# Performance work log

Hardware: AMD Instinct MI355X
Metric: run time of the kernel (lower is better)

## Reference

```python
import math
import jax, jax.numpy as jnp
from jax import lax

D_MODEL = 1024
BATCH = 32
SEQ = 256
DEPTH = 2
DEC_BATCH = 2
DEC_SEQ = 2048
PAST_LEN = 512

GRID_W = 64
N_AH_LAYERS = (DEPTH + 1) // 2
N_ML_LAYERS = DEPTH // 2
A_HEADS = 4
A_KV_HEADS = 2
A_GROUP = A_HEADS // A_KV_HEADS
A_HEAD_DIM = 128
A_Q = A_HEADS * A_HEAD_DIM
A_KV = A_KV_HEADS * A_HEAD_DIM
Q_BLOCK = 128
ROPE_THETA = 10000.0
HY_CH = D_MODEL // 2
HY_BANDS = 8
HY_EMB = 1 + 2 * HY_BANDS
HY_W = 64
HY_TARGET = 1e-2
HY_FAST_PCT = 0.3
HY_SLOW_PCT = 1.5
HY_MAX_DECAY = math.log(HY_TARGET) / HY_FAST_PCT
HY_MIN_DECAY = math.log(HY_TARGET) / HY_SLOW_PCT
AH_IN = A_Q + 2 * A_KV + 3 * HY_CH
AH_OUT = A_Q + HY_CH
ML_HEADS = 8
ML_HEAD_DIM = D_MODEL // ML_HEADS
ML_W = ML_HEADS * ML_HEAD_DIM
ML_IN = 4 * ML_W + 4 * ML_HEADS
ML_CHUNK = 64
D_FF = 2816
NORM_EPS = 1e-6
NEG_BIG = -1e30


def rms_norm(x, g):
    xf = x.astype(jnp.float32)
    y = xf * lax.rsqrt(jnp.mean(xf * xf, axis=-1, keepdims=True) + NORM_EPS)
    return (y * g.astype(jnp.float32)).astype(x.dtype)


def modulate(x, g, shift, scale):
    return rms_norm(x, g) * (1.0 + scale) + shift


def dwconv3(x, w, b):
    L = x.shape[1]
    xp = jnp.pad(x, ((0, 0), (1, 1), (0, 0)))
    return xp[:, :L] * w[0] + xp[:, 1:L + 1] * w[1] + xp[:, 2:] * w[2] + b


def axial_rope(L):
    rows = L // GRID_W
    row = jnp.repeat(jnp.arange(rows, dtype=jnp.float32), GRID_W)
    col = jnp.tile(jnp.arange(GRID_W, dtype=jnp.float32), rows)
    n_freq = A_HEAD_DIM // 4
    inv = ROPE_THETA ** (-jnp.arange(n_freq, dtype=jnp.float32) / n_freq)
    ang = jnp.concatenate([row[:, None] * inv, col[:, None] * inv], axis=-1)
    return jnp.cos(ang), jnp.sin(ang)


def apply_rope(x, cos, sin):
    half = x.shape[-1] // 2
    xf = x.astype(jnp.float32)
    x1, x2 = xf[..., :half], xf[..., half:]
    c, s = cos[None, :, None, :], sin[None, :, None, :]
    return jnp.concatenate([x1 * c - x2 * s, x1 * s + x2 * c], axis=-1).astype(x.dtype)


def block_attention(q, k, v):
    B, Lq = q.shape[0], q.shape[1]
    nb = Lq // Q_BLOCK
    qb = q.astype(jnp.float32).reshape(B, nb, Q_BLOCK, A_KV_HEADS, A_GROUP, A_HEAD_DIM)
    qb = jnp.moveaxis(qb, 1, 0)
    kf, vf = k.astype(jnp.float32), v.astype(jnp.float32)
    scale = A_HEAD_DIM ** -0.5

    def one_block(qi):
        s = jnp.einsum('bqkgd,bskd->bkgqs', qi, kf) * scale
        p = jax.nn.softmax(s, axis=-1)
        return jnp.einsum('bkgqs,bskd->bqkgd', p, vf)

    o = lax.map(one_block, qb)
    return jnp.moveaxis(o, 0, 1).reshape(B, Lq, A_Q).astype(q.dtype)


def hyena_filters(L, w1, b1, w2, b2, w3, b3, sin_freq):
    t = jnp.linspace(0.0, 1.0, L, dtype=jnp.float32)
    bands = jnp.arange(1, HY_BANDS + 1, dtype=jnp.float32)
    ang = 2.0 * jnp.pi * t[:, None] * bands
    z = jnp.concatenate([t[:, None], jnp.cos(ang), jnp.sin(ang)], axis=-1)
    h = jnp.sin(sin_freq[0] * (z @ w1 + b1))
    h = jnp.sin(sin_freq[1] * (h @ w2 + b2))
    filt = (h @ w3 + b3).astype(jnp.float32)
    deltas = jnp.abs(jnp.linspace(HY_MIN_DECAY, HY_MAX_DECAY, HY_CH, dtype=jnp.float32))
    window = jnp.exp(-t[:, None] * deltas)
    filt = filt.reshape(L, 2, HY_CH) * window[:, None, :]
    return filt[:, 0], filt[:, 1]


def long_conv(v, h):
    L = v.shape[1]
    n = 2 * L
    V = jnp.fft.rfft(v, n=n, axis=1)
    Hf = jnp.fft.rfft(h, n=n, axis=0)
    return jnp.fft.irfft(V * Hf[None], n=n, axis=1)[:, :L]


def hyena_mixer(u, conv_w, conv_b, w1, b1, w2, b2, w3, b3, sin_freq, skip):
    L = u.shape[1]
    uc = dwconv3(u, conv_w, conv_b)
    x0, x1, v = uc[..., :HY_CH], uc[..., HY_CH:2 * HY_CH], uc[..., 2 * HY_CH:]
    v = (v * x1).astype(jnp.float32)
    h_f, h_b = hyena_filters(L, w1, b1, w2, b2, w3, b3, sin_freq)
    y = long_conv(v, h_f) + jnp.flip(long_conv(jnp.flip(v, axis=1), h_b), axis=1) + skip * v
    return (y * x0).astype(u.dtype)


def attn_hyena_mixer(x, lat, w_in, w_out, q_norm, k_norm, hy):
    B, L, _ = x.shape
    proj = x @ w_in
    q = rms_norm(proj[..., :A_Q].reshape(B, L, A_HEADS, A_HEAD_DIM), q_norm)
    k = rms_norm(proj[..., A_Q:A_Q + A_KV].reshape(B, L, A_KV_HEADS, A_HEAD_DIM), k_norm)
    v = proj[..., A_Q + A_KV:A_Q + 2 * A_KV].reshape(B, L, A_KV_HEADS, A_HEAD_DIM)
    u = proj[..., A_Q + 2 * A_KV:]
    if lat is None:
        k_all, v_all = k, v
    else:
        (cos, sin), ctx_k, ctx_v = lat
        q = apply_rope(q, cos, sin)
        k_all = jnp.concatenate([apply_rope(k, cos, sin), ctx_k.astype(k.dtype)], axis=1)
        v_all = jnp.concatenate([v, ctx_v.astype(v.dtype)], axis=1)
    attn = block_attention(q, k_all, v_all)
    hyo = hyena_mixer(u, *hy)
    out = jnp.concatenate([attn, hyo], axis=-1) @ w_out
    return out, k, v


def mlstm_chunked(q, k, v, ig, fg, C0, n0, m0):
    B, H, L, dh = q.shape
    nc = L // ML_CHUNK

    def chunks(a):
        return jnp.moveaxis(a.reshape(B, H, nc, ML_CHUNK, *a.shape[3:]), 2, 0)

    lower = jnp.tril(jnp.ones((ML_CHUNK, ML_CHUNK), dtype=bool))

    def step(carry, inp):
        C, n, m = carry
        qc, kc, vc, ic, lfc = inp
        b = jnp.cumsum(lfc, axis=-1)
        dmat = jnp.where(lower, b[..., :, None] - b[..., None, :] + ic[..., None, :], NEG_BIG)
        inter = b + m[..., None]
        mt = jnp.maximum(inter, jnp.max(dmat, axis=-1))
        w_intra = jnp.exp(dmat - mt[..., None])
        w_inter = jnp.exp(inter - mt)
        s = jnp.einsum('bhtd,bhsd->bhts', qc, kc) * w_intra
        num = w_inter[..., None] * jnp.einsum('bhvk,bhtk->bhtv', C, qc) + jnp.einsum('bhts,bhsv->bhtv', s, vc)
        den = w_inter * jnp.einsum('bhk,bhtk->bht', n, qc) + jnp.sum(s, axis=-1)
        h = num / jnp.maximum(jnp.abs(den), jnp.exp(-mt))[..., None]
        m_new = mt[..., -1]
        w_state = jnp.exp(b[..., -1] + m - m_new)
        w_tok = jnp.exp(b[..., -1:] - b + ic - m_new[..., None])
        C_new = w_state[..., None, None] * C + jnp.einsum('bhs,bhsv,bhsk->bhvk', w_tok, vc, kc)
        n_new = w_state[..., None] * n + jnp.einsum('bhs,bhsk->bhk', w_tok, kc)
        return (C_new, n_new, m_new), h

    (C, n, m), h = lax.scan(step, (C0, n0, m0),
                            (chunks(q), chunks(k), chunks(v), chunks(ig), chunks(jax.nn.log_sigmoid(fg))))
    h = jnp.moveaxis(h, 0, 2).reshape(B, H, L, dh)
    return h, (C, n, m)


def mlstm_mixer(x, C0, n0, m0, w_in, b_gates, conv_w, conv_b, head_norm, w_out):
    B, L, _ = x.shape
    proj = x @ w_in
    qk = jax.nn.silu(dwconv3(proj[..., :2 * ML_W], conv_w, conv_b))
    v = proj[..., 2 * ML_W:3 * ML_W]
    o = proj[..., 3 * ML_W:4 * ML_W]
    gates = (proj[..., 4 * ML_W:] + b_gates).astype(jnp.float32)
    gates = gates.reshape(B, L, 4, ML_HEADS).transpose(2, 0, 3, 1)

    def heads(a):
        return a.reshape(B, L, ML_HEADS, ML_HEAD_DIM).transpose(0, 2, 1, 3).astype(jnp.float32)

    q = heads(qk[..., :ML_W])
    k = heads(qk[..., ML_W:]) * (ML_HEAD_DIM ** -0.5)
    vh = heads(v)
    C0, n0, m0 = C0.astype(jnp.float32), n0.astype(jnp.float32), m0.astype(jnp.float32)
    h_f, (Cf, nf, mf) = mlstm_chunked(q, k, vh, gates[0], gates[2], C0[:, 0], n0[:, 0], m0[:, 0])

    def rev(a):
        return jnp.flip(a, axis=2)

    h_b, (Cb, nb, mb) = mlstm_chunked(rev(q), rev(k), rev(vh), rev(gates[1]), rev(gates[3]),
                                      C0[:, 1], n0[:, 1], m0[:, 1])
    h = (h_f + rev(h_b)).transpose(0, 2, 1, 3)
    h = rms_norm(h, head_norm.reshape(ML_HEADS, ML_HEAD_DIM)).reshape(B, L, ML_W).astype(x.dtype)
    out = (h * jax.nn.sigmoid(o)) @ w_out
    state = (jnp.stack([Cf, Cb], axis=1), jnp.stack([nf, nb], axis=1), jnp.stack([mf, mb], axis=1))
    return out, state


def conv_ffn(x, w_up, conv_w, conv_b, w_down):
    h = dwconv3(x @ w_up, conv_w, conv_b)
    return (jax.nn.gelu(h[..., :D_FF], approximate=False) * h[..., D_FF:]) @ w_down


def setup_inputs(seed: int = 0) -> dict:
    key = jax.random.key(seed)
    keys = iter(jax.random.split(key, 64))

    def nrm(shape, scale):
        return scale * jax.random.normal(next(keys), shape, jnp.float32)

    def gain(shape):
        return 1.0 + nrm(shape, 0.05)

    LA, LM = N_AH_LAYERS, N_ML_LAYERS
    inp = {}
    inp['x_prompt'] = nrm((BATCH, SEQ, D_MODEL), 1.0)
    inp['x_sample'] = nrm((DEC_BATCH, DEC_SEQ, D_MODEL), 1.0)
    inp['cache_attn_k'] = nrm((DEC_BATCH, LA, PAST_LEN, A_KV_HEADS, A_HEAD_DIM), 1.0)
    inp['cache_attn_v'] = nrm((DEC_BATCH, LA, PAST_LEN, A_KV_HEADS, A_HEAD_DIM), 1.0)
    inp['state_mlstm_C'] = nrm((DEC_BATCH, LM, 2, ML_HEADS, ML_HEAD_DIM, ML_HEAD_DIM), 0.3)
    inp['state_mlstm_n'] = nrm((DEC_BATCH, LM, 2, ML_HEADS, ML_HEAD_DIM), 0.3)
    inp['state_mlstm_m'] = jax.random.uniform(next(keys), (DEC_BATCH, LM, 2, ML_HEADS), jnp.float32, 0.0, 3.0)
    inp['c'] = nrm((DEC_BATCH, D_MODEL), 1.0)
    inp['c_ctx'] = nrm((D_MODEL,), 1.0)
    inp['w_mod'] = nrm((DEPTH, D_MODEL, 6 * D_MODEL), 0.5 * D_MODEL ** -0.5)
    inp['b_mod'] = nrm((DEPTH, 6 * D_MODEL), 0.1)
    inp['norm_mix_pre'] = gain((DEPTH, D_MODEL))
    inp['norm_mix_post'] = gain((DEPTH, D_MODEL))
    inp['norm_ffn_pre'] = gain((DEPTH, D_MODEL))
    inp['norm_ffn_post'] = gain((DEPTH, D_MODEL))
# ... rest of the reference not shown
```

## Files before the change

### kernel.hip

```cpp
#include <hip/hip_runtime.h>
#include <hip/hip_cooperative_groups.h>
#include <cstdio>
#include <cstdint>
namespace cg = cooperative_groups;

typedef unsigned short bf16_t;
typedef short bf16x8 __attribute__((ext_vector_type(8)));
typedef short s16x4 __attribute__((ext_vector_type(4)));
typedef float f32x4 __attribute__((ext_vector_type(4)));
typedef float f32x8 __attribute__((ext_vector_type(8)));
typedef float f32x16 __attribute__((ext_vector_type(16)));
typedef unsigned u32x4 __attribute__((ext_vector_type(4)));
typedef unsigned u32x2 __attribute__((ext_vector_type(2)));

constexpr int T_TOK = 12288, TPR = 8192;
constexpr int LDS_BYTES = 131072;
constexpr int NPH = 40;

constexpr size_t OFF_WIN0 = 0, OFF_WOUT0 = 5242880, OFF_WUP0 = 7340032, OFF_WUP1 = 18874368, OFF_WDN0 = 30408704,
                 OFF_WDN1 = 36175872, OFF_WIN1 = 41943040, OFF_WOUT1 = 50855936, OFF_MOD = 52953088, OFF_P = 53100544,
                 OFF_G = 191512576, WS_END = 260718592;
constexpr size_t P_QA = 62914560, P_KA = 75497472, P_VA = 82313216, P_X0 = 89128960;
constexpr size_t P_GT = 100663296, P_A2 = 102236160;
constexpr size_t G_VV = 25165824, G_HB = 25165824;
// ... 190 lines not shown
    if (HAS_A) {
      float ss = 0.f;
#pragma unroll
      for (int j = 0; j < 4; ++j) ss += x[j].x * x[j].x + x[j].y * x[j].y + x[j].z * x[j].z + x[j].w * x[j].w;
      ss = wave_sum(ss); const float rs = rsqrtf(ss * (1.f / 1024.f) + 1e-6f);
#pragma unroll
      for (int j = 0; j < 4; ++j) {
        float4 pg = *(const float4*)(preg + j * 256 + lane * 4);
        float4 sh = *(const float4*)(ms + shift_m * 1024 + j * 256 + lane * 4);
        float4 sc = *(const float4*)(ms + (shift_m + 1) * 1024 + j * 256 + lane * 4);
        float y0 = x[j].x * rs * pg.x * (1.f + sc.x) + sh.x, y1 = x[j].y * rs * pg.y * (1.f + sc.y) + sh.y;
        float y2 = x[j].z * rs * pg.z * (1.f + sc.z) + sh.z, y3 = x[j].w * rs * pg.w * (1.f + sc.w) + sh.w;
        u32x2 w = {cvtpk(y0, y1), cvtpk(y2, y3)};
        *(u32x2*)(A + (long)row * 1024 + j * 256 + lane * 4) = w;
      }
    }
  }
}

constexpr int BM = 256, BK = 64, HALF = 128, WGM = 8, HT = HALF * BK;
__device__ __forceinline__ int lds_byte(int r, int c) {
  int st = (r >> 4) * 2 + (c >> 5), rr = r & 15, cc = c & 31, ob = rr * 64 + cc * 2;
  return st * 1024 + (ob ^ (((ob >> 9) & 1) << 5));
}
__device__ __forceinline__ void stage_rc(int b, int& R, int& C) {
  int st = b / 1024, sb = b % 1024, swz = sb ^ (((sb >> 9) & 1) << 5);
  R = (st >> 1) * 16 + swz / 64; C = (st & 1) * 32 + (swz % 64) / 2;
}

template <int MODE, int LDC>
__device__ __forceinline__ void gemm_phase(const int wv, const bf16_t* __restrict__ A, const bf16_t* __restrict__ Bt, int N, int K,
                                           void* Cout, float* GT) {
  const int tidx = ltid(wv);
  extern __shared__ __attribute__((aligned(16))) char shm_raw[];
  bf16_t* shm = (bf16_t*)shm_raw;
#define SA(b, h) (shm + ((b) * 2 + (h)) * HT)
#define SB(b, h) (shm + (4 + (b) * 2 + (h)) * HT)
#define STAGE(P, BASE, br, kt) do { const bf16_t* _gb = (BASE) + ((long)(br) * K + (long)(kt) * BK); \
    __builtin_amdgcn_global_load_lds((const unsigned*)(_gb + soff0), (unsigned*)((char*)(P) + sl0), 16, 0, 0); \
    __builtin_amdgcn_global_load_lds((const unsigned*)(_gb + soff1), (unsigned*)((char*)(P) + sl0 + 8192), 16, 0, 0); } while (0)
#define LDA(dst, b, h) _Pragma("unroll") for (int m = 0; m < 4; ++m) _Pragma("unroll") for (int k = 0; k < 2; ++k) \
    dst[m][k] = *reinterpret_cast<const bf16x8*>((char*)SA(b, h) + lds_byte(wr * 64 + m * 16 + fr, k * 32 + fq * 8))
#define LDB(dst, b, h) _Pragma("unroll") for (int n = 0; n < 2; ++n) _Pragma("unroll") for (int k = 0; k < 2; ++k) \
    dst[n][k] = *reinterpret_cast<const bf16x8*>((char*)SB(b, h) + lds_byte(wc * 32 + n * 16 + fr, k * 32 + fq * 8))
#define MMA(ai, bj, At, Bt_) do { __builtin_amdgcn_s_setprio(1); \
    _Pragma("unroll") for (int m = 0; m < 4; ++m) _Pragma("unroll") for (int n = 0; n < 2; ++n) _Pragma("unroll") for (int k = 0; k < 2; ++k) \
      acc[ai][bj][m][n] = __builtin_amdgcn_mfma_f32_16x16x32_bf16(At[m][k], Bt_[n][k], acc[ai][bj][m][n], 0, 0, 0); \
    __builtin_amdgcn_s_setprio(0); } while (0)
#define WAIT_V(n) asm volatile("s_waitcnt vmcnt(" #n ")" ::: "memory")
#define WAIT_L(n) asm volatile("s_waitcnt lgkmcnt(" #n ")" ::: "memory")
#define BAR __builtin_amdgcn_s_barrier()
#define SCHED __builtin_amdgcn_sched_barrier(0)
  const int nM = T_TOK / BM, nN = N / BM, nwg = nM * nN;
  const int wid = wv, lane = tidx & 63, wr = wid >> 2, wc = wid & 3, fr = lane & 15, fq = lane >> 4;
  const int nt = K / BK;
  unsigned soff0, soff1; const int sl0 = tidx * 16;
  { int _r, _c; stage_rc(sl0, _r, _c); soff0 = (unsigned)(_r * K + _c); stage_rc(sl0 + 8192, _r, _c); soff1 = (unsigned)(_r * K + _c); }
  for (int tile = blockIdx.x; tile < nwg; tile += gridDim.x) {
    int wgt = tile;
    { const int q = nwg / 8, r = nwg % 8, xcd = wgt % 8, off = wgt / 8;
      wgt = (xcd < r ? xcd * (q + 1) : r * (q + 1) + (xcd - r) * q) + off; }
    const int nig = WGM * nN, gid = wgt / nig, fm = gid * WGM, gsz = min(nM - fm, WGM);
    const int pm = fm + ((wgt % nig) % gsz), pn = (wgt % nig) / gsz, brow = pm * BM, bcol = pn * BM;
    f32x4 acc[2][2][4][2] = {};
    bf16x8 At[4][2], B0[2][2], B1[2][2];
    STAGE(SB(0, 0), Bt, bcol, 0); STAGE(SA(0, 0), A, brow, 0);
    STAGE(SB(0, 1), Bt, bcol + HALF, 0); STAGE(SA(0, 1), A, brow + HALF, 0);
    if (wr == 1) BAR;
    WAIT_V(4); BAR;
    STAGE(SB(1, 0), Bt, bcol, 1); STAGE(SA(1, 0), A, brow, 1); STAGE(SB(1, 1), Bt, bcol + HALF, 1);
    WAIT_V(6); BAR;
    for (int t = 0; t < nt - 2; t += 2) {
      LDB(B0, 0, 0); SCHED; LDA(At, 0, 0); STAGE(SA(1, 1), A, brow + HALF, t + 1);
      WAIT_L(8); BAR; WAIT_L(0); MMA(0, 0, At, B0); BAR; SCHED;
      LDB(B1, 0, 1); STAGE(SB(0, 0), Bt, bcol, t + 2);
      BAR; WAIT_L(0); MMA(0, 1, At, B1); BAR;
      LDA(At, 0, 1); STAGE(SA(0, 0), A, brow, t + 2);
      BAR; WAIT_L(0); MMA(1, 0, At, B0); BAR; SCHED;
      STAGE(SB(0, 1), Bt, bcol + HALF, t + 2);
      WAIT_V(6); BAR; MMA(1, 1, At, B1); BAR;
      LDB(B0, 1, 0); SCHED; LDA(At, 1, 0); STAGE(SA(0, 1), A, brow + HALF, t + 2);
      WAIT_L(8); BAR; WAIT_L(0); MMA(0, 0, At, B0); BAR; SCHED;
      LDB(B1, 1, 1); STAGE(SB(1, 0), Bt, bcol, t + 3);
      BAR; WAIT_L(0); MMA(0, 1, At, B1); BAR;
      LDA(At, 1, 1); STAGE(SA(1, 0), A, brow, t + 3);
      BAR; WAIT_L(0); MMA(1, 0, At, B0); BAR; SCHED;
      STAGE(SB(1, 1), Bt, bcol + HALF, t + 3);
      WAIT_V(6); BAR; MMA(1, 1, At, B1); BAR;
    }
    { LDB(B0, 0, 0); LDA(At, 0, 0); STAGE(SA(1, 1), A, brow + HALF, nt - 1);
      BAR; WAIT_L(0); MMA(0, 0, At, B0); BAR;
      LDB(B1, 0, 1); BAR; WAIT_L(0); MMA(0, 1, At, B1); BAR;
      LDA(At, 0, 1); WAIT_V(4); BAR; WAIT_L(0); MMA(1, 0, At, B0); MMA(1, 1, At, B1); BAR; }
    { LDB(B0, 1, 0); LDA(At, 1, 0); WAIT_V(2); BAR; WAIT_L(0); MMA(0, 0, At, B0); BAR;
      LDB(B1, 1, 1); WAIT_V(0); BAR; WAIT_L(0); MMA(0, 1, At, B1); BAR;
      LDA(At, 1, 1); BAR; WAIT_L(0); MMA(1, 0, At, B0); MMA(1, 1, At, B1); BAR; }
    if (wr == 0) BAR;
    {
      const int le = llane();
      const int fr = le & 15, fq = le >> 4;
      const long base = (long)(brow + wr * 64) * LDC + bcol + wc * 32 + (unsigned)(fq * 4 * LDC + fr);
      if (MODE == 0 || (MODE == 2 && pn < 16)) {
        bf16_t* cp = (bf16_t*)Cout + base;
#pragma unroll
        for (int ai = 0; ai < 2; ++ai)
#pragma unroll
          for (int m = 0; m < 4; ++m)
#pragma unroll
            for (int j = 0; j < 4; ++j) {
              bf16_t* rp = cp + (ai * HALF + m * 16 + j) * LDC;
#pragma unroll
              for (int bj = 0; bj < 2; ++bj)
#pragma unroll
                for (int n = 0; n < 2; ++n) rp[bj * HALF + n * 16] = f2bf(acc[ai][bj][m][n][j]);
            }
      } else if (MODE == 1) {
        float* cp = (float*)Cout + base;
#pragma unroll
        for (int ai = 0; ai < 2; ++ai)
#pragma unroll
          for (int m = 0; m < 4; ++m)
#pragma unroll
            for (int j = 0; j < 4; ++j) {
              float* rp = cp + (ai * HALF + m * 16 + j) * LDC;
#pragma unroll
              for (int bj = 0; bj < 2; ++bj)
#pragma unroll
                for (int n = 0; n < 2; ++n) rp[bj * HALF + n * 16] = acc[ai][bj][m][n][j];
            }
      } else {
        if (wc == 0) {
          float* gp = GT + (long)(brow + wr * 64) * 32 + (unsigned)(fq * 4 * 32 + fr);
#pragma unroll
          for (int ai = 0; ai < 2; ++ai)
#pragma unroll
            for (int m = 0; m < 4; ++m)
#pragma unroll
              for (int j = 0; j < 4; ++j)
#pragma unroll
                for (int n = 0; n < 2; ++n) gp[(ai * HALF + m * 16 + j) * 32 + n * 16] = acc[ai][0][m][n][j];
        }
      }
    }
    __syncthreads();
  }
#undef SA
#undef SB
#undef STAGE
#undef LDA
#undef LDB
#undef MMA
}

__device__ __forceinline__ void post_inproj0(const int wv, const Params& p, const int zq, const bf16_t* __restrict__ P0, bf16_t* __restrict__ QA, bf16_t* __restrict__ KA,
                                             bf16_t* __restrict__ VA, float* __restrict__ VV, bf16_t* __restrict__ X0) {
  const int tidx = ltid(wv);
  const int wid = wv, lane = tidx & 63;
  const float* qn = p.in[zq + 21]; const float* kn = p.in[zq + 22]; const float* cw = p.in[zq + 23]; const float* cb = p.in[zq + 24];
  float* outK = p.out + O_K; float* outV = p.out + O_V;
  for (int i = blockIdx.x * 512 + tidx; i < 2 * 512 * 256 / 4; i += gridDim.x * 512) {
    int e = i * 4; int b = e / (512 * 256), rem = e % (512 * 256);
    float4 kk = *(const float4*)(p.in[zq + 2] + e); float4 vv = *(const float4*)(p.in[zq + 3] + e);
    long d = (long)(8192 + b * 2560 + 2048) * 256 + rem;
    u32x2 wk = {cvtpk(kk.x, kk.y), cvtpk(kk.z, kk.w)}; u32x2 wv = {cvtpk(vv.x, vv.y), cvtpk(vv.z, vv.w)};
    *(u32x2*)(KA + d) = wk; *(u32x2*)(VA + d) = wv;
  }
  const int fi = lane & 31;
  const float inv = exp2f(-(float)fi * (13.287712379549449f / 32.f));
  for (int row = blockIdx.x * 8 + wid; row < T_TOK; row += gridDim.x * 8) {
    const bool samp = row >= TPR;
    const int L = samp ? 2048 : 256;
    const int tl = samp ? (row - TPR) % 2048 : row % 256;
    const long krow = samp ? (long)(8192 + ((row - TPR) / 2048) * 2560 + tl) : (long)row;
    const bf16_t* base = P0 + (long)row * 2560;
    float cs = 1.f, sn = 0.f;
    if (samp) { float pos = (lane < 32) ? (float)(tl / 64) : (float)(tl % 64); float ang = pos * inv; cs = cosf(ang); sn = sinf(ang); }
#pragma unroll
    for (int hh = 0; hh < 6; ++hh) {
      float x1 = bf2f(base[hh * 128 + lane]), x2 = bf2f(base[hh * 128 + 64 + lane]);
      float ss = wave_sum(x1 * x1 + x2 * x2);
      float rs = rsqrtf(ss * (1.f / 128.f) + 1e-6f);
      const float* gw = hh < 4 ? qn : kn;
      float y1 = x1 * rs * gw[lane], y2 = x2 * rs * gw[64 + lane];
      if (hh >= 4 && !samp) { outK[(long)row * 256 + (hh - 4) * 128 + lane] = y1; outK[(long)row * 256 + (hh - 4) * 128 + 64 + lane] = y2; }
      float o1 = y1 * cs - y2 * sn, o2 = y1 * sn + y2 * cs;
      if (hh < 4) { QA[(long)row * 512 + hh * 128 + lane] = f2bf(o1); QA[(long)row * 512 + hh * 128 + 64 + lane] = f2bf(o2); }
      else { KA[krow * 256 + (hh - 4) * 128 + lane] = f2bf(o1); KA[krow * 256 + (hh - 4) * 128 + 64 + lane] = f2bf(o2); }
    }
    {
      u32x2 w = *(const u32x2*)(base + 768 + lane * 4);
      *(u32x2*)(VA + krow * 256 + lane * 4) = w;
      if (!samp) { float4 f = make_float4(bflo(w[0]), bfhi(w[0]), bflo(w[1]), bfhi(w[1])); *(float4*)(outV + (long)row * 256 + lane * 4) = f; }
    }
    {
      const int c8 = lane * 8;
      float uc[3][8];
#pragma unroll
      for (int g = 0; g < 3; ++g) {
        const int col = g * 512 + c8;
        float um[8], u0[8], up[8];
        u32x4 z4 = {0u, 0u, 0u, 0u};
        u32x4 wm = (tl > 0) ? *(const u32x4*)(base - 2560 + 1024 + col) : z4;
        u32x4 w0 = *(const u32x4*)(base + 1024 + col);
        u32x4 wp = (tl < L - 1) ? *(const u32x4*)(base + 2560 + 1024 + col) : z4;
        unpack8(wm, um); unpack8(w0, u0); unpack8(wp, up);
#pragma unroll
        for (int e = 0; e < 8; ++e)
          uc[g][e] = cw[col + e] * um[e] + cw[1536 + col + e] * u0[e] + cw[3072 + col + e] * up[e] + cb[col + e];
      }
      float vvv[8];
#pragma unroll
      for (int e = 0; e < 8; ++e) vvv[e] = uc[2][e] * uc[1][e];
      *(float4*)(VV + (long)row * 512 + c8) = make_float4(vvv[0], vvv[1], vvv[2], vvv[3]);
      *(float4*)(VV + (long)row * 512 + c8 + 4) = make_float4(vvv[4], vvv[5], vvv[6], vvv[7]);
      *(u32x4*)(X0 + (long)row * 512 + c8) = pack8(uc[0]);
    }
  }
}

constexpr int AD = 128, ANW = 8, QBLK = 32, KVBLK = 64;
constexpr float ASCALE = 0.088388347648318440f;
constexpr float ATHR = 8.f;
constexpr int LDQ = 512, LDK = 256, LDO = 1024;
constexpr size_t SHM_V = KVBLK * AD * 2, SHM_K = KVBLK * AD * 2;
#define KSWZ(row, colB) ((row) * 256 + ((colB) ^ (((row) & 7) << 4)))
#define SBAR() __builtin_amdgcn_sched_barrier(0)

__device__ __forceinline__ void partialSM(f32x16& p0, f32x16& p1, float& m_reg, float& mn, float& alpha) {
  constexpr float C = ASCALE * 1.4426950408889634f;
  float pmax = p0[0];
#pragma unroll
  for (int r = 1; r < 16; ++r) pmax = fmaxf(pmax, p0[r]);
#pragma unroll
  for (int r = 0; r < 16; ++r) pmax = fmaxf(pmax, p1[r]);
  { auto rr = __builtin_amdgcn_permlane32_swap(__float_as_uint(pmax), __float_as_uint(pmax), false, false);
    pmax = fmaxf(__uint_as_float(rr[0]), __uint_as_float(rr[1])); }
  if (__builtin_expect(__all(pmax - m_reg <= ATHR / ASCALE), 1)) { mn = m_reg; alpha = 1.f; }
  else { mn = fmaxf(m_reg, pmax); alpha = __builtin_amdgcn_exp2f((m_reg - mn) * C); m_reg = mn; }
  float mnC = -mn * C;
#pragma unroll
  for (int r = 0; r < 16; ++r) p0[r] = fmaf(p0[r], C, mnC);
#pragma unroll
  for (int r = 0; r < 16; ++r) p1[r] = fmaf(p1[r], C, mnC);
#pragma unroll
  for (int r = 0; r < 16; ++r) p0[r] = __builtin_amdgcn_exp2f(p0[r]);
}
__device__ __forceinline__ void finishSM(f32x16& p0, f32x16& p1, float alpha, float& l_reg, bf16x8& pa0, bf16x8& pa1, bf16x8& pa2, bf16x8& pa3) {
#pragma unroll
  for (int r = 0; r < 16; ++r) p1[r] = __builtin_amdgcn_exp2f(p1[r]);
  float ps = 0;
#pragma unroll
  for (int r = 0; r < 16; ++r) ps += p0[r];
#pragma unroll
  for (int r = 0; r < 16; ++r) ps += p1[r];
  { auto rr = __builtin_amdgcn_permlane32_swap(__float_as_uint(ps), __float_as_uint(ps), false, false);
    ps = __uint_as_float(rr[0]) + __uint_as_float(rr[1]); }
  l_reg = l_reg * alpha + ps;
#define PK4(P, BASE, OUT) do { unsigned a0 = cvtpk(P[BASE + 0], P[BASE + 1]), a1 = cvtpk(P[BASE + 2], P[BASE + 3]);   \
    unsigned b0 = cvtpk(P[BASE + 4], P[BASE + 5]), b1 = cvtpk(P[BASE + 6], P[BASE + 7]);                              \
    auto r0 = __builtin_amdgcn_permlane32_swap(a0, b0, false, false); auto r1 = __builtin_amdgcn_permlane32_swap(a1, b1, false, false); \
    u32x4 w = {r0[0], r1[0], r0[1], r1[1]}; OUT = *reinterpret_cast<bf16x8*>(&w); } while (0)
  PK4(p0, 0, pa0); PK4(p0, 8, pa1); PK4(p1, 0, pa2); PK4(p1, 8, pa3);
#undef PK4
}
__device__ __forceinline__ void qkt(f32x16& p0, f32x16& p1, const bf16_t* Ks, const bf16x8* qr, int r32, int hi) {
  p0 = f32x16{}; p1 = f32x16{};
#pragma unroll
  for (int d0 = 0; d0 < 8; ++d0) { int cb = (d0 * 16 + hi * 8) * 2;
    bf16x8 b0 = *reinterpret_cast<const bf16x8*>((const char*)Ks + KSWZ(r32, cb));
    bf16x8 b1 = *reinterpret_cast<const bf16x8*>((const char*)Ks + KSWZ(32 + r32, cb));
    p0 = __builtin_amdgcn_mfma_f32_32x32x16_bf16(b0, qr[d0], p0, 0, 0, 0);
    p1 = __builtin_amdgcn_mfma_f32_32x32x16_bf16(b1, qr[d0], p1, 0, 0, 0); }
}
__device__ __forceinline__ int v_st(int k, int c) { const int kk = (k & ~0xC) | ((k & 4) << 1) | ((k & 8) >> 1); return ((kk >> 3) * 4 + (c >> 5)) * 512 + ((kk & 7) * 32 + (c & 31)) * 2; }
__device__ __forceinline__ int v_rd_base(int lane) { return ((lane & 3) << 3) | (((lane >> 2) & 3) << 6) | (((lane >> 4) & 1) << 5) | (((lane >> 5) & 1) << 8); }
constexpr int v_rd_off(int d0, int ks, int half) { return d0 * 512 + ks * 4096 + half * 2048; }
template <int OFF> __device__ __forceinline__ s16x4 tr_read(int vb) {
  s16x4 r; asm volatile("ds_read_b64_tr_b16 %0, %1 offset:%2" : "=&v"(r) : "v"(vb), "i"(OFF) : "memory"); return r;
}
template <int D0> __device__ __forceinline__ void pv_one(f32x16& od, int vb, bf16x8 pa0, bf16x8 pa1, bf16x8 pa2, bf16x8 pa3) {
  const s16x4 l0 = tr_read<v_rd_off(D0, 0, 0)>(vb), h0 = tr_read<v_rd_off(D0, 0, 1)>(vb), l1 = tr_read<v_rd_off(D0, 1, 0)>(vb), h1 = tr_read<v_rd_off(D0, 1, 1)>(vb);
  const s16x4 l2 = tr_read<v_rd_off(D0, 2, 0)>(vb), h2 = tr_read<v_rd_off(D0, 2, 1)>(vb), l3 = tr_read<v_rd_off(D0, 3, 0)>(vb), h3 = tr_read<v_rd_off(D0, 3, 1)>(vb);
  asm volatile("s_waitcnt lgkmcnt(0)" ::: "memory"); SBAR();
#define PK(L, H) (bf16x8){L[0], L[1], L[2], L[3], H[0], H[1], H[2], H[3]}
  od = __builtin_amdgcn_mfma_f32_32x32x16_bf16(pa0, PK(l0, h0), od, 0, 0, 0);
  od = __builtin_amdgcn_mfma_f32_32x32x16_bf16(pa1, PK(l1, h1), od, 0, 0, 0);
  od = __builtin_amdgcn_mfma_f32_32x32x16_bf16(pa2, PK(l2, h2), od, 0, 0, 0);
  od = __builtin_amdgcn_mfma_f32_32x32x16_bf16(pa3, PK(l3, h3), od, 0, 0, 0);
#undef PK
}
__device__ __forceinline__ void pv_d0(f32x16* o, int vb, bf16x8 pa0, bf16x8 pa1, bf16x8 pa2, bf16x8 pa3) {
  pv_one<0>(o[0], vb, pa0, pa1, pa2, pa3); pv_one<1>(o[1], vb, pa0, pa1, pa2, pa3); pv_one<2>(o[2], vb, pa0, pa1, pa2, pa3); pv_one<3>(o[3], vb, pa0, pa1, pa2, pa3);
}

__device__ __forceinline__ void attn_dense_body(const int wv, const bf16_t* __restrict__ Qb, const bf16_t* __restrict__ Kh, const bf16_t* __restrict__ Vh,
                                                bf16_t* __restrict__ Ob, int seq, char* lds) {
  const int tidx = ltid(wv);
  const int tid = tidx, wid = wv, lane = tid & 63, r32 = lane & 31, hi = lane >> 5;
  bf16_t* V_lds = (bf16_t*)lds; bf16_t* K_lds = (bf16_t*)(lds + 2 * SHM_V);
  float* ws = (float*)(lds + 2 * SHM_V + 2 * SHM_K) + wid * 64; float* li_l = ws; float* al_l = ws + 32;
  float m_reg = -1e30f, l_reg = 0; f32x16 o[4] = {}; bf16x8 qr[8];
  const bf16_t* Qw = Qb + (long)(wid * QBLK + r32) * LDQ + hi * 8;
#pragma unroll
  for (int d0 = 0; d0 < 8; ++d0) qr[d0] = *reinterpret_cast<const bf16x8*>(Qw + d0 * 16);
  const int sr = tid >> 4, sc = (tid & 15) * 8, vst0 = v_st(sr, sc), vst1 = v_st(32 + sr, sc);
  const int vb0 = (int)(uintptr_t)V_lds + v_rd_base(lane);
// ... 354 lines not shown
        cacc[i] = mma_nt<64>(VsT + vb2 * 32 * 72, 72, KwT + kb * 32 * 72, 72, cacc[i], r32, hi);
#pragma unroll
        for (int r = 0; r < 16; ++r) Cb[(vb2 * 32 + crow(r, hi)) * 136 + kb * 32 + r32] = f2bf(cacc[i][r]);
      }
      if (tid < 128) {
        float s = 0.f;
#pragma unroll
        for (int q = 0; q < 8; ++q) { float f[8]; unpack8(*(const u32x4*)(KwT + tid * 72 + q * 8), f);
#pragma unroll
          for (int e = 0; e < 8; ++e) s += f[e]; }
        nvec[tid] = w_state * nvec[tid] + s;
      }
      m = m_new;
      __syncthreads();
    }
    if (mode == 0) {
      float* Co = p.out + O_C + (long)((seq * 2 + dir) * 8 + h) * 16384;
#pragma unroll
      for (int i = 0; i < 2; ++i) { const int kb = (wid & 1) * 2 + i;
#pragma unroll
        for (int r = 0; r < 16; ++r) Co[(vb2 * 32 + crow(r, hi)) * 128 + kb * 32 + r32] = cacc[i][r]; }
      if (tid < 128) p.out[O_N + ((seq * 2 + dir) * 8 + h) * 128 + tid] = nvec[tid];
      if (tid == 0) p.out[O_M + (seq * 2 + dir) * 8 + h] = m;
    } else if (mode == 1) {
#pragma unroll
      for (int i = 0; i < 4; ++i) { const int id = tid + 512 * i, row = id >> 4, ck = id & 15;
        *(u32x4*)(DC + (long)su * 16384 + row * 128 + ck * 8) = *(const u32x4*)(Cb + row * 136 + ck * 8); }
      if (tid < 128) DN[su * 128 + tid] = nvec[tid];
      if (tid == 0) { SC[su * 4] = sv_M; SC[su * 4 + 1] = sv_b; }
    }
  }
  __syncthreads();
}

__device__ __forceinline__ void mlstm_scan(const int wv, const Params& p, const int zq, bf16_t* DC, float* DN, float* SC) {
  const int tidx = ltid(wv);
  for (int g = blockIdx.x * 512 + tidx; g < 32 * 4096; g += gridDim.x * 512) {
    const int sidx = g >> 12, e4 = (g & 4095) * 4;
    const int b = sidx >> 4, h = (sidx >> 1) & 7, dir = sidx & 1;
    const float4 c0 = *(const float4*)(p.in[zq + 4] + (long)((b * 2 + dir) * 8 + h) * 16384 + e4);
    float C0 = c0.x, C1 = c0.y, C2 = c0.z, C3 = c0.w;
    float m = p.in[zq + 6][(b * 2 + dir) * 8 + h];
#pragma unroll 4
    for (int c = 0; c < 32; ++c) {
      const int u = sidx * 32 + c;
      const float amax = SC[u * 4], b63 = SC[u * 4 + 1];
      const float Mc = fmaxf(m, amax);
      const float ws = __expf(m - Mc), wd = __expf(amax - Mc);
      u32x2* dp = (u32x2*)(DC + (long)u * 16384 + e4);
      const u32x2 d = *dp;
      u32x2 o = {cvtpk(C0, C1), cvtpk(C2, C3)};
      *dp = o;
      C0 = ws * C0 + wd * bflo(d[0]); C1 = ws * C1 + wd * bfhi(d[0]); C2 = ws * C2 + wd * bflo(d[1]); C3 = ws * C3 + wd * bfhi(d[1]);
      m = b63 + Mc;
    }
  }
  for (int g = blockIdx.x * 512 + tidx; g < 32 * 128; g += gridDim.x * 512) {
    const int sidx = g >> 7, k = g & 127;
    const int b = sidx >> 4, h = (sidx >> 1) & 7, dir = sidx & 1;
    float n = p.in[zq + 5][((b * 2 + dir) * 8 + h) * 128 + k];
    float m = p.in[zq + 6][(b * 2 + dir) * 8 + h];
    for (int c = 0; c < 32; ++c) {
      const int u = sidx * 32 + c;
      const float amax = SC[u * 4], b63 = SC[u * 4 + 1];
      const float Mc = fmaxf(m, amax);
      const float ws = __expf(m - Mc), wd = __expf(amax - Mc);
      const float dn = DN[u * 128 + k];
      DN[u * 128 + k] = n;
      if (k == 0) SC[u * 4 + 2] = m;
      n = ws * n + wd * dn;
      m = b63 + Mc;
    }
  }
}

#undef ML_LOADRAW
#undef ML_GATES
__device__ __forceinline__ void mlstm_post(const int wv, const Params& p, const int zq, const bf16_t* __restrict__ HF, const bf16_t* __restrict__ HB,
                                           const bf16_t* __restrict__ P1, bf16_t* __restrict__ A) {
  const int tidx = ltid(wv);
  const int wid = wv, lane = tidx & 63;
  const float* hn = p.in[zq + 37];
  for (int row = blockIdx.x * 8 + wid; row < T_TOK; row += gridDim.x * 8) {
    float hv[16], t0[8], t1[8];
    unpack8(*(const u32x4*)(HF + (long)row * 1024 + lane * 16), hv); unpack8(*(const u32x4*)(HF + (long)row * 1024 + lane * 16 + 8), hv + 8);
    unpack8(*(const u32x4*)(HB + (long)row * 1024 + lane * 16), t0); unpack8(*(const u32x4*)(HB + (long)row * 1024 + lane * 16 + 8), t1);
    float ss = 0.f;
#pragma unroll
    for (int e = 0; e < 8; ++e) { hv[e] += t0[e]; hv[8 + e] += t1[e]; }
#pragma unroll
    for (int e = 0; e < 16; ++e) ss += hv[e] * hv[e];
    ss += __shfl_xor(ss, 1); ss += __shfl_xor(ss, 2); ss += __shfl_xor(ss, 4);
    const float rs = rsqrtf(ss * (1.f / 128.f) + 1e-6f);
    float ov[16];
    unpack8(*(const u32x4*)(P1 + (long)row * 4096 + 3072 + lane * 16), ov); unpack8(*(const u32x4*)(P1 + (long)row * 4096 + 3072 + lane * 16 + 8), ov + 8);
    float y[16];
#pragma unroll
    for (int e = 0; e < 16; ++e) y[e] = hv[e] * rs * hn[lane * 16 + e] * (1.f / (1.f + __expf(-ov[e])));
    *(u32x4*)(A + (long)row * 1024 + lane * 16) = pack8(y);
    *(u32x4*)(A + (long)row * 1024 + lane * 16 + 8) = pack8(y + 8);
  }
}

__device__ __forceinline__ void gsync(const int wv, unsigned* bar, const unsigned k) {
  const int tidx = ltid(wv);
  asm volatile("s_waitcnt vmcnt(0)" ::: "memory");
  __syncthreads();
  if (tidx == 0) {
    __builtin_amdgcn_fence(__ATOMIC_RELEASE, "agent");
    asm volatile("s_waitcnt vmcnt(0)" ::: "memory");
    const unsigned g = blockIdx.x & 7u;
    const unsigned ng = (gridDim.x + 7u - g) >> 3;
    const unsigned ngroups = gridDim.x < 8u ? gridDim.x : 8u;
    const unsigned old = __hip_atomic_fetch_add(bar + g * 32, 1u, __ATOMIC_RELAXED, __HIP_MEMORY_SCOPE_AGENT);
    if (old + 1u == k * ng) {
      const unsigned o2 = __hip_atomic_fetch_add(bar + 256, 1u, __ATOMIC_RELAXED, __HIP_MEMORY_SCOPE_AGENT);
      if (o2 + 1u == k * ngroups) {
#pragma unroll
        for (int q = 0; q < 8; ++q) __hip_atomic_store(bar + 512 + q * 32, k, __ATOMIC_RELAXED, __HIP_MEMORY_SCOPE_AGENT);
      }
    }
    while (__hip_atomic_load(bar + 512 + g * 32, __ATOMIC_RELAXED, __HIP_MEMORY_SCOPE_AGENT) < k) __builtin_amdgcn_s_sleep(4);
    __builtin_amdgcn_fence(__ATOMIC_ACQUIRE, "agent");
    asm volatile("s_waitcnt vmcnt(0)" ::: "memory");
  }
  __syncthreads();
}

__global__ void __launch_bounds__(512) mega(Params p, int ph_lo, int ph_hi) {
  const int wv = __builtin_amdgcn_readfirstlane(threadIdx.x >> 6);
  if (ph_hi < 0) { cg::this_grid().sync(); }
  unsigned* bar = (unsigned*)(p.ws + WS_END);
  char* ws = p.ws;
  bf16_t* Wt_in0 = (bf16_t*)(ws + OFF_WIN0); bf16_t* Wt_out0 = (bf16_t*)(ws + OFF_WOUT0);
  bf16_t* Wt_up0 = (bf16_t*)(ws + OFF_WUP0); bf16_t* Wt_up1 = (bf16_t*)(ws + OFF_WUP1);
  bf16_t* Wt_dn0 = (bf16_t*)(ws + OFF_WDN0); bf16_t* Wt_dn1 = (bf16_t*)(ws + OFF_WDN1);
  bf16_t* Wt_in1 = (bf16_t*)(ws + OFF_WIN1); bf16_t* Wt_out1 = (bf16_t*)(ws + OFF_WOUT1);
  float* modv = (float*)(ws + OFF_MOD);
  char* Pr = ws + OFF_P; char* Gr = ws + OFF_G;
  bf16_t* Pb = (bf16_t*)Pr; bf16_t* R = (bf16_t*)Pr;
  bf16_t* QA = (bf16_t*)(Pr + P_QA); bf16_t* KA = (bf16_t*)(Pr + P_KA); bf16_t* VA = (bf16_t*)(Pr + P_VA); bf16_t* X0 = (bf16_t*)(Pr + P_X0);
  float* GT = (float*)(Pr + P_GT); bf16_t* A2 = (bf16_t*)(Pr + P_A2);
  bf16_t* A = (bf16_t*)Gr; bf16_t* Gb = (bf16_t*)Gr; float* VV = (float*)(Gr + G_VV);
  bf16_t* HF = (bf16_t*)Gr; bf16_t* HB = (bf16_t*)(Gr + G_HB);
  bf16_t* DCb = (bf16_t*)(Pr + P_A2); float* DNb = (float*)(Gr + 50331648); float* SCb = DNb + 1024 * 128;
  float* X = p.out;
  float* F256 = p.out + O_C + 512; float* F2048 = p.out + O_C + 512 * 512 + 512;
  const float* mod0 = modv; const float* mod1 = modv + 3 * 6144;
  unsigned bk = 0;
#define PH(i, ...) if (ph_lo <= (i) && (i) < ph_hi) { const int zq = opq(); __VA_ARGS__; if ((i) + 1 < ph_hi) gsync(wv, bar, ++bk); }
  PH(0, {
    conv_w(wv, p.in[zq + 19], Wt_in0, 1024, 2560, 2560);
    conv_w(wv, p.in[zq + 20], Wt_out0, 1024, 1024, 1024);
    conv_w(wv, p.in[zq + 15], Wt_up0, 1024, 5632, 5632);
    conv_w(wv, p.in[zq + 18], Wt_dn0, 2816, 1024, 1024);
    conv_w(wv, p.in[zq + 33], Wt_in1, 1024, 4128, 4352);
    mod_phase(wv, p, zq, modv);
    filt_phase(wv, p, zq, F256, F2048);
  })
  PH(1, (row_phase<true, false, true>(wv, p, zq, nullptr, nullptr, mod0, 0, nullptr, p.in[zq + 11], mod0, 0, A)))
  PH(2, (gemm_phase<0, 2560>(wv, A, Wt_in0, 2560, 1024, Pb, nullptr)))
  PH(3, post_inproj0(wv, p, zq, Pb, QA, KA, VA, VV, X0))
  PH(4, mix0_phase(wv, p, zq, QA, KA, VA, VV, X0, F256, F2048, A))
  PH(5, (gemm_phase<0, 1024>(wv, A, Wt_out0, 1024, 1024, R, nullptr)))
  PH(6, (row_phase<true, true, true>(wv, p, zq, R, p.in[zq + 12], mod0, 2, X, p.in[zq + 13], mod0, 3, A)))
  PH(7, (gemm_phase<0, 5632>(wv, A, Wt_up0, 5632, 1024, Pb, nullptr)))
  PH(8, ffn_act_phase(wv, Pb, p.in[zq + 16], p.in[zq + 17], Gb))
  PH(9, (gemm_phase<0, 1024>(wv, Gb, Wt_dn0, 1024, 2816, R, nullptr)))
  PH(10, (row_phase<false, true, true>(wv, p, zq, R, p.in[zq + 14], mod0, 5, X, p.in[zq + 11] + 1024, mod1, 0, A)))
  PH(11, (gemm_phase<2, 4096>(wv, A, Wt_in1, 4352, 1024, Pb, GT)))
  PH(12, {
    mlstm_phase(wv, p, zq, Pb, GT, HF, HB, DCb, DNb, SCb, 0);
    conv_w(wv, p.in[zq + 15] + (long)1024 * 5632, Wt_up1, 1024, 5632, 5632);
    conv_w(wv, p.in[zq + 18] + (long)2816 * 1024, Wt_dn1, 2816, 1024, 1024);
    conv_w(wv, p.in[zq + 38], Wt_out1, 1024, 1024, 1024);
  })
  PH(13, mlstm_scan(wv, p, zq, DCb, DNb, SCb))
  PH(21, mlstm_phase(wv, p, zq, Pb, GT, HF, HB, DCb, DNb, SCb, 1))
  PH(14, mlstm_post(wv, p, zq, HF, HB, Pb, A2))
  PH(15, (gemm_phase<0, 1024>(wv, A2, Wt_out1, 1024, 1024, R, nullptr)))
  PH(16, (row_phase<false, true, true>(wv, p, zq, R, p.in[zq + 12] + 1024, mod1, 2, X, p.in[zq + 13] + 1024, mod1, 3, A)))
  PH(17, (gemm_phase<0, 5632>(wv, A, Wt_up1, 5632, 1024, Pb, nullptr)))
  PH(18, ffn_act_phase(wv, Pb, p.in[zq + 16] + 3 * 5632, p.in[zq + 17] + 5632, Gb))
  PH(19, (gemm_phase<0, 1024>(wv, Gb, Wt_dn1, 1024, 2816, R, nullptr)))
  PH(39, (row_phase<false, true, false>(wv, p, zq, R, p.in[zq + 14] + 1024, mod1, 5, X, nullptr, mod1, 0, nullptr)))
#undef PH
}

extern "C" void kernel_launch(void* const* d_in, const int* in_sizes, int n_in, void* d_out, int out_size, void* d_ws, size_t ws_size,
                              hipStream_t stream) {
  static int grid_blocks = 0;
  if (!grid_blocks) {
    if (ws_size < WS_END + 4096) fprintf(stderr, "kernel_launch: workspace too small: %zu < %zu\n", ws_size, (size_t)WS_END);
    hipFuncSetAttribute((const void*)mega, hipFuncAttributeMaxDynamicSharedMemorySize, LDS_BYTES);
    int dev = 0, cus = 0, per = 0;
    hipGetDevice(&dev);
    hipDeviceGetAttribute(&cus, hipDeviceAttributeMultiprocessorCount, dev);
    hipOccupancyMaxActiveBlocksPerMultiprocessor(&per, mega, 512, LDS_BYTES);
    if (per < 1) { fprintf(stderr, "kernel_launch: occupancy query returned %d\n", per); per = 1; }
    grid_blocks = cus;
  }
  Params p{};
  for (int i = 0; i < 39; ++i) p.in[i] = (const float*)d_in[i];
  p.out = (float*)d_out; p.ws = (char*)d_ws;
  int lo = 0, hi = NPH;
  (void)hipMemsetAsync((char*)d_ws + WS_END, 0, 4096, stream);
  void* args[] = {&p, &lo, &hi};
  hipError_t e = hipLaunchCooperativeKernel((void*)mega, dim3(grid_blocks), dim3(512), args, LDS_BYTES, stream);
  if (e != hipSuccess) fprintf(stderr, "cooperative launch failed: %s (grid %d)\n", hipGetErrorString(e), grid_blocks);
}
```

Before: 1.678 ms.

## Defer weight conversions into idle blocks of later GEMM phases; split mLSTM gate GEMM

Moves the bf16 transposed conversion of the FFN up, FFN down and mLSTM input weights out of the first phase. They now run alongside the out-projection and up-projection GEMM phases and start at a block offset, so blocks left idle by the GEMM tiling do the conversion work. The mLSTM in-projection GEMM also drops its special gate-column mode: the 4096 main columns go through the plain GEMM and the 32 gate columns use a new small MFMA kernel that writes fp32 gates. This should shorten the serial prologue and simplify the gate path, but it relies on conv_w taking a start-block argument and on the offsets really matching the idle blocks.

```diff
diff --git a/kernel.hip b/kernel.hip
--- a/kernel.hip
+++ b/kernel.hip
@@ -366,6 +366,30 @@
 #undef MMA
 }
 
+__device__ __forceinline__ void gates_phase(const int wv, const bf16_t* __restrict__ A, const bf16_t* __restrict__ Wg, float* __restrict__ GT) {
+  const int lane = llane();
+  const int fr = lane & 15, fq = lane >> 4;
+  for (int mt = wv * (int)gridDim.x + (int)blockIdx.x; mt < T_TOK / 16; mt += 8 * (int)gridDim.x) {
+    const bf16_t* ap = A + (long)(mt * 16 + fr) * 1024 + fq * 8;
+    const bf16_t* b0p = Wg + (long)fr * 1024 + fq * 8;
+    const bf16_t* b1p = Wg + (long)(16 + fr) * 1024 + fq * 8;
+    f32x4 acc0 = {0.f, 0.f, 0.f, 0.f}, acc1 = {0.f, 0.f, 0.f, 0.f};
+#pragma unroll 8
+    for (int k0 = 0; k0 < 1024; k0 += 32) {
+      const bf16x8 a = *reinterpret_cast<const bf16x8*>(ap + k0);
+      const bf16x8 b0 = *reinterpret_cast<const bf16x8*>(b0p + k0);
+      const bf16x8 b1 = *reinterpret_cast<const bf16x8*>(b1p + k0);
+      acc0 = __builtin_amdgcn_mfma_f32_16x16x32_bf16(a, b0, acc0, 0, 0, 0);
+      acc1 = __builtin_amdgcn_mfma_f32_16x16x32_bf16(a, b1, acc1, 0, 0, 0);
+    }
+#pragma unroll
+    for (int j = 0; j < 4; ++j) {
+      GT[(long)(mt * 16 + fq * 4 + j) * 32 + fr] = acc0[j];
+      GT[(long)(mt * 16 + fq * 4 + j) * 32 + 16 + fr] = acc1[j];
+    }
+  }
+}
+
 __device__ __forceinline__ void post_inproj0(const int wv, const Params& p, const int zq, const bf16_t* __restrict__ P0, bf16_t* __restrict__ QA, bf16_t* __restrict__ KA,
                                              bf16_t* __restrict__ VA, float* __restrict__ VV, bf16_t* __restrict__ X0) {
   const int tidx = ltid(wv);
@@ -1026,9 +1050,6 @@
   PH(0, {
     conv_w(wv, p.in[zq + 19], Wt_in0, 1024, 2560, 2560);
     conv_w(wv, p.in[zq + 20], Wt_out0, 1024, 1024, 1024);
-    conv_w(wv, p.in[zq + 15], Wt_up0, 1024, 5632, 5632);
-    conv_w(wv, p.in[zq + 18], Wt_dn0, 2816, 1024, 1024);
-    conv_w(wv, p.in[zq + 33], Wt_in1, 1024, 4128, 4352);
     mod_phase(wv, p, zq, modv);
     filt_phase(wv, p, zq, F256, F2048);
   })
@@ -1036,13 +1057,17 @@
   PH(2, (gemm_phase<0, 2560>(wv, A, Wt_in0, 2560, 1024, Pb, nullptr)))
   PH(3, post_inproj0(wv, p, zq, Pb, QA, KA, VA, VV, X0))
   PH(4, mix0_phase(wv, p, zq, QA, KA, VA, VV, X0, F256, F2048, A))
-  PH(5, (gemm_phase<0, 1024>(wv, A, Wt_out0, 1024, 1024, R, nullptr)))
+  PH(5, { gemm_phase<0, 1024>(wv, A, Wt_out0, 1024, 1024, R, nullptr);
+    conv_w(wv, p.in[zq + 15], Wt_up0, 1024, 5632, 5632, gridDim.x > 192 ? 192 : 0); })
   PH(6, (row_phase<true, true, true>(wv, p, zq, R, p.in[zq + 12], mod0, 2, X, p.in[zq + 13], mod0, 3, A)))
-  PH(7, (gemm_phase<0, 5632>(wv, A, Wt_up0, 5632, 1024, Pb, nullptr)))
+  PH(7, { gemm_phase<0, 5632>(wv, A, Wt_up0, 5632, 1024, Pb, nullptr);
+    const int ib = (int)(1056u % gridDim.x);
+    conv_w(wv, p.in[zq + 18], Wt_dn0, 2816, 1024, 1024, ib);
+    conv_w(wv, p.in[zq + 33], Wt_in1, 1024, 4128, 4352, ib); })
   PH(8, ffn_act_phase(wv, Pb, p.in[zq + 16], p.in[zq + 17], Gb))
   PH(9, (gemm_phase<0, 1024>(wv, Gb, Wt_dn0, 1024, 2816, R, nullptr)))
   PH(10, (row_phase<false, true, true>(wv, p, zq, R, p.in[zq + 14], mod0, 5, X, p.in[zq + 11] + 1024, mod1, 0, A)))
-  PH(11, (gemm_phase<2, 4096>(wv, A, Wt_in1, 4352, 1024, Pb, GT)))
+  PH(11, { gemm_phase<0, 4096>(wv, A, Wt_in1, 4096, 1024, Pb, nullptr); gates_phase(wv, A, Wt_in1 + (long)4096 * 1024, GT); })
   PH(12, {
     mlstm_phase(wv, p, zq, Pb, GT, HF, HB, DCb, DNb, SCb, 0);
     conv_w(wv, p.in[zq + 15] + (long)1024 * 5632, Wt_up1, 1024, 5632, 5632);
```

Result: faster. 1.638 ms (-2.4%).
